# Kernel optimization log

Measured on AMD Instinct MI355X. Metric: run time of the kernel, lower is better.

The kernel has to match this reference:

```python
import math
import jax, jax.numpy as jnp
from jax import lax


D_MODEL = 1024
BATCH = 8
SEQ = 8192
DEPTH = 2

GRID_W = 64
CTX_LEN = 256
N_BRANCH = 4
BR_WIDTH = 256
MLA_HEADS = 4
MLA_NOPE = 64
MLA_ROPE = 32
MLA_V = 64
MLA_Q_LORA = 256
MLA_KV_LORA = 128
GMLP_GROUPS = 4
GMLP_CHUNK = 128
DIFF_HEADS = 4
DIFF_D = 32
DN_HEADS = 4
DN_DK = 64
DN_DV = 64
DN_CONV = 3
DN_CHUNK = 64

Q_BLOCK = 128
ROPE_BASE = 10000.0
LN_EPS = 1e-6
DEEPNORM_ALPHA = (2 * DEPTH) ** 0.25
DEEPNORM_BETA = (8 * DEPTH) ** -0.25

MLA_COLS = MLA_Q_LORA + MLA_KV_LORA + MLA_ROPE
GMLP_COLS = 2 * BR_WIDTH
DIFF_COLS = 3 * DIFF_HEADS * 2 * DIFF_D
DN_COLS = 3 * BR_WIDTH + 4 * DN_HEADS
GATE_COLS = N_BRANCH * BR_WIDTH
IN_COLS = MLA_COLS + GMLP_COLS + DIFF_COLS + DN_COLS + GATE_COLS
IN_SPLITS = [MLA_COLS, MLA_COLS + GMLP_COLS, MLA_COLS + GMLP_COLS + DIFF_COLS,
             MLA_COLS + GMLP_COLS + DIFF_COLS + DN_COLS]


def layer_norm(x):
    xf = x.astype(jnp.float32)
    mu = jnp.mean(xf, -1, keepdims=True)
    var = jnp.mean(jnp.square(xf - mu), -1, keepdims=True)
    return ((xf - mu) * lax.rsqrt(var + LN_EPS)).astype(x.dtype)


def rms_norm(x, g):
    xf = x.astype(jnp.float32)
    return (xf * lax.rsqrt(jnp.mean(xf * xf, -1, keepdims=True) + LN_EPS)).astype(x.dtype) * g


def l2_normalize(x):
    xf = x.astype(jnp.float32)
    return (xf * lax.rsqrt(jnp.sum(xf * xf, -1, keepdims=True) + LN_EPS)).astype(x.dtype)


def axial_angles(n, rot_dim):
    rows = n // GRID_W
    row = jnp.repeat(jnp.arange(rows, dtype=jnp.float32), GRID_W)
    col = jnp.tile(jnp.arange(GRID_W, dtype=jnp.float32), rows)
    axis_dim = rot_dim // 2
    inv_freq = ROPE_BASE ** (-jnp.arange(0, axis_dim, 2, dtype=jnp.float32) / axis_dim)
    return row[:, None] * inv_freq, col[:, None] * inv_freq


def rope_1d(x, ang):
    cos = jnp.cos(ang)[None, :, None, :].astype(x.dtype)
    sin = jnp.sin(ang)[None, :, None, :].astype(x.dtype)
    x1, x2 = jnp.split(x, 2, axis=-1)
    return jnp.concatenate([x1 * cos - x2 * sin, x2 * cos + x1 * sin], -1)


def rope_2d(x, angles):
    ang_row, ang_col = angles
    xr, xc = jnp.split(x, 2, axis=-1)
    return jnp.concatenate([rope_1d(xr, ang_row), rope_1d(xc, ang_col)], -1)


def sweep_query_blocks(fn, *qs):
    b, t = qs[0].shape[:2]
    nb = t // Q_BLOCK
    blocks = tuple(jnp.swapaxes(q.reshape(b, nb, Q_BLOCK, *q.shape[2:]), 0, 1) for q in qs)
    out = lax.map(lambda blk: fn(*blk), blocks)
    return jnp.swapaxes(out, 0, 1).reshape(b, t, *out.shape[3:])


def softmax_probs(q, k, scale):
    s = jnp.einsum('bqhd,bkhd->bhqk', q, k).astype(jnp.float32) * scale
    return jax.nn.softmax(s, axis=-1)


def mla_project(p, q_norm, w_uq, kv_norm, w_ukv, angles):
    b, t = p.shape[:2]
    cq, ckv, kr = jnp.split(p, [MLA_Q_LORA, MLA_Q_LORA + MLA_KV_LORA], -1)
    q = (rms_norm(cq, q_norm) @ w_uq).reshape(b, t, MLA_HEADS, MLA_NOPE + MLA_ROPE)
    q_nope, q_rope = jnp.split(q, [MLA_NOPE], -1)
    kv = (rms_norm(ckv, kv_norm) @ w_ukv).reshape(b, t, MLA_HEADS, MLA_NOPE + MLA_V)
    k_nope, v = jnp.split(kv, [MLA_NOPE], -1)
    kr = kr[:, :, None, :]
    if angles is not None:
        q_rope = rope_2d(q_rope, angles)
        kr = rope_2d(kr, angles)
    q = jnp.concatenate([q_nope, q_rope], -1)
    k = jnp.concatenate([k_nope, jnp.broadcast_to(kr, (b, t, MLA_HEADS, MLA_ROPE))], -1)
    return q, k, v


def mla_branch(px, pc, angles, q_norm, w_uq, kv_norm, w_ukv, need_ctx):
    b, t = px.shape[:2]
    qx, kx, vx = mla_project(px, q_norm, w_uq, kv_norm, w_ukv, angles)
    qc, kc, vc = mla_project(pc, q_norm, w_uq, kv_norm, w_ukv, None)
    scale = (MLA_NOPE + MLA_ROPE) ** -0.5

    def attend(k, v):
        def block(qb):
            p = softmax_probs(qb, k, scale).astype(v.dtype)
            return jnp.einsum('bhqk,bkhd->bqhd', p, v)
        return block

    k_all = jnp.concatenate([kx, kc], 1)
    v_all = jnp.concatenate([vx, vc], 1)
    yx = sweep_query_blocks(attend(k_all, v_all), qx).reshape(b, t, BR_WIDTH)
    yc = sweep_query_blocks(attend(kc, vc), qc).reshape(b, pc.shape[1], BR_WIDTH) if need_ctx else None
    return yx, yc


def gmlp_branch(p, ln_g, w_s, b_s):
    b, t = p.shape[:2]
    z = jax.nn.gelu(p)
    u, v = jnp.split(z, 2, -1)
    v = layer_norm(v) * ln_g
    v = v.reshape(b, t // GMLP_CHUNK, GMLP_CHUNK, GMLP_GROUPS, BR_WIDTH // GMLP_GROUPS)
    v = jnp.einsum('gpq,bnqgc->bnpgc', w_s, v) + b_s.T[:, :, None]
    return u * v.reshape(b, t, BR_WIDTH)


def diff_project(p, angles):
    b, t = p.shape[:2]
    q, k, v = jnp.split(p, [2 * DIFF_HEADS * DIFF_D, 4 * DIFF_HEADS * DIFF_D], -1)
    q = q.reshape(b, t, DIFF_HEADS, 2, DIFF_D)
    k = k.reshape(b, t, DIFF_HEADS, 2, DIFF_D)
    q1, q2, k1, k2 = q[..., 0, :], q[..., 1, :], k[..., 0, :], k[..., 1, :]
    if angles is not None:
        q1, q2, k1, k2 = (rope_2d(a, angles) for a in (q1, q2, k1, k2))
    return q1, q2, k1, k2, v.reshape(b, t, DIFF_HEADS, 2 * DIFF_D)


def diff_branch(px, pc, angles, lq1, lk1, lq2, lk2, norm_g, lam_init, need_ctx):
    b, t = px.shape[:2]
    lam = (jnp.exp(jnp.sum((lq1 * lk1).astype(jnp.float32)))
           - jnp.exp(jnp.sum((lq2 * lk2).astype(jnp.float32))) + lam_init)
    scale = DIFF_D ** -0.5
    q1x, q2x, k1x, k2x, vx = diff_project(px, angles)
    q1c, q2c, k1c, k2c, vc = diff_project(pc, None)

    def attend(k1, k2, v):
        def block(q1b, q2b):
            p = softmax_probs(q1b, k1, scale) - lam * softmax_probs(q2b, k2, scale)
            return jnp.einsum('bhqk,bkhd->bqhd', p.astype(v.dtype), v)
        return block

    def finish(o):
        return (rms_norm(o, norm_g) * (1.0 - lam_init)).reshape(o.shape[0], o.shape[1], BR_WIDTH)

    k1_all = jnp.concatenate([k1x, k1c], 1)
    k2_all = jnp.concatenate([k2x, k2c], 1)
    v_all = jnp.concatenate([vx, vc], 1)
    yx = finish(sweep_query_blocks(attend(k1_all, k2_all, v_all), q1x, q2x))
    yc = finish(sweep_query_blocks(attend(k1c, k2c, vc), q1c, q2c)) if need_ctx else None
    return yx, yc


def short_conv(x, w):
    t = x.shape[1]
    pad = DN_CONV // 2
    xp = jnp.pad(x, ((0, 0), (pad, pad), (0, 0)))
    y = xp[:, 0:t] * w[0]
    for i in range(1, DN_CONV):
        y = y + xp[:, i:i + t] * w[i]
    return y


def dn_prep(p, conv_w, a_log, dt_bias):
    b, t = p.shape[:2]
    qkv, a, bb = jnp.split(p, [3 * BR_WIDTH, 3 * BR_WIDTH + 2 * DN_HEADS], -1)
    qkv = jax.nn.silu(short_conv(qkv, conv_w))
    q, k, v = jnp.split(qkv, 3, -1)
    q = l2_normalize(q.reshape(b, t, DN_HEADS, DN_DK)) * (DN_DK ** -0.5)
    k = l2_normalize(k.reshape(b, t, DN_HEADS, DN_DK))
    v = v.reshape(b, t, DN_HEADS, DN_DV)
    a = a.reshape(b, t, 2, DN_HEADS).astype(jnp.float32)
    bb = bb.reshape(b, t, 2, DN_HEADS).astype(jnp.float32)
    g = -jnp.exp(a_log.astype(jnp.float32)) * jax.nn.softplus(a + dt_bias.astype(jnp.float32))
    beta = jax.nn.sigmoid(bb)
    return q, k, v, g, beta


def gated_delta_chunked(q, k, v, g, beta, s0):
    b, t, h, _ = q.shape
    dv = v.shape[-1]
    n = t // DN_CHUNK

    def chunked(a):
        a = a.astype(jnp.float32).reshape(b, n, DN_CHUNK, h, *a.shape[3:])
        return jnp.moveaxis(a, (1, 3), (0, 2))

    qc, kc, vc, gc, bc = chunked(q), chunked(k), chunked(v), chunked(g), chunked(beta)
    gam = jnp.cumsum(gc, -1)
    idx = jnp.arange(DN_CHUNK)
    incl = idx[:, None] >= idx[None, :]
    strict = idx[:, None] > idx[None, :]
    decay = jnp.exp(jnp.where(incl, gam[..., :, None] - gam[..., None, :], -jnp.inf))
    kb = kc * bc[..., None]
    a_mat = jnp.where(strict, jnp.einsum('nbhid,nbhjd->nbhij', kb, kc) * decay, 0.0)
    m = a_mat + jnp.eye(DN_CHUNK, dtype=jnp.float32)
    u = lax.linalg.triangular_solve(m, vc * bc[..., None], left_side=True, lower=True, unit_diagonal=True)
    w = lax.linalg.triangular_solve(m, kb * jnp.exp(gam)[..., None], left_side=True, lower=True,
                                    unit_diagonal=True)
    qk = jnp.where(incl, jnp.einsum('nbhid,nbhjd->nbhij', qc, kc) * decay, 0.0)
    q_dec = qc * jnp.exp(gam)[..., None]
    k_dec = kc * jnp.exp(gam[..., -1:] - gam)[..., None]
    last = jnp.exp(gam[..., -1])

    def step(s, xs):
        u_i, w_i, qk_i, qd_i, kd_i, last_i = xs
        v_new = u_i - jnp.einsum('bhcd,bhde->bhce', w_i, s)
        o_i = jnp.einsum('bhcd,bhde->bhce', qd_i, s) + jnp.einsum('bhij,bhje->bhie', qk_i, v_new)
        s = s * last_i[..., None, None] + jnp.einsum('bhcd,bhce->bhde', kd_i, v_new)
        return s, o_i

    s, o = lax.scan(step, s0.astype(jnp.float32), (u, w, qk, q_dec, k_dec, last))
    o = jnp.moveaxis(o, (0, 2), (1, 3)).reshape(b, t, h, dv)
    return o, s


def run_direction(q, k, v, g, beta, s0, d):
    if d == 0:
        return gated_delta_chunked(q, k, v, g[:, :, 0], beta[:, :, 0], s0)
    fl = lambda a: jnp.flip(a, 1)
    o, s = gated_delta_chunked(fl(q), fl(k), fl(v), fl(g[:, :, 1]), fl(beta[:, :, 1]), s0)
    return fl(o), s


def deltanet_branch(px, pc, conv_w, a_log, dt_bias, norm_g, need_ctx):
    b, t = px.shape[:2]
    qx, kx, vx, gx, bx = dn_prep(px, conv_w, a_log, dt_bias)
    qc, kc, vc, gcx, bcx = dn_prep(pc, conv_w, a_log, dt_bias)
    s0 = jnp.zeros((b, DN_HEADS, DN_DK, DN_DV), jnp.float32)
    oc_f, sc_f = run_direction(qc, kc, vc, gcx, bcx, s0, 0)
    oc_b, sc_b = run_direction(qc, kc, vc, gcx, bcx, s0, 1)
    ox_f, _ = run_direction(qx, kx, vx, gx, bx, sc_f, 0)
    ox_b, _ = run_direction(qx, kx, vx, gx, bx, sc_b, 1)

    def finish(o):
        return rms_norm(o.astype(px.dtype), norm_g).reshape(o.shape[0], o.shape[1], BR_WIDTH)

# ... rest of the reference not shown
```

## Files before the change

### kernel.hip

```cpp
#include <hip/hip_runtime.h>
#include <hip/hip_cooperative_groups.h>
#include <cstdio>
#include <cstdint>
namespace cg = cooperative_groups;
#ifndef EXP_ATTN2
#define EXP_ATTN2 0
#endif
#ifndef EXP_SCAN2
#define EXP_SCAN2 0
#endif
#ifndef EXP_DNL2
#define EXP_DNL2 0
#endif
#ifndef EXP_SYNC
#define EXP_SYNC 0
#endif
#ifndef EXP_WIN2
#define EXP_WIN2 0
#endif
#ifndef EXP_ROWS2
#define EXP_ROWS2 0
#endif
#ifndef EXP_GATE2
#define EXP_GATE2 0
// ... 272 lines not shown
__device__ __forceinline__ float shx(float v, int lane, int m) { return __int_as_float(__builtin_amdgcn_ds_bpermute((lane ^ m) << 2, __float_as_int(v))); }
template <int CTRL> __device__ __forceinline__ float dppf(float v) { return __int_as_float(__builtin_amdgcn_update_dpp(0, __float_as_int(v), CTRL, 0xf, 0xf, true)); }
__device__ __forceinline__ float gsum16(float v, int lane) { v += dppf<0xB1>(v); v += dppf<0x4E>(v); v += dppf<0x141>(v); v += dppf<0x140>(v); return v; }
__device__ __forceinline__ float wsum(float v, int lane) { v = gsum16(v, lane); v += shx(v, lane, 16); v += shx(v, lane, 32); return v; }
__device__ __forceinline__ float siluf(float x) { return x * __builtin_amdgcn_rcpf(1.0f + __expf(-x)); }
__device__ __forceinline__ float sigmf(float x) { return __builtin_amdgcn_rcpf(1.0f + __expf(-x)); }
__device__ __forceinline__ float gelu_tanh(float x) { const float u = 0.7978845608028654f * (x + 0.044715f * x * x * x); const float e = __expf(2.0f * u); const float th = 1.0f - 2.0f * __builtin_amdgcn_rcpf(1.0f + e); return 0.5f * x * (1.0f + th); }

struct RowInfo { int b; int t; bool isctx; };
__device__ __forceinline__ RowInfo row_info(int hf, int r) {
    RowInfo ri;
    if (r < RX) { ri.b = hf * HB + (r >> 13); ri.t = r & (SEQ - 1); ri.isctx = false; }
    else { const int rc = r - RX; ri.b = hf * HB + (rc >> 8); ri.t = rc & (CL - 1); ri.isctx = true; }
    return ri;
}
__device__ __forceinline__ const GAS float* row_src(const LAS Params& P, int l, const RowInfo& ri) {
    if (!ri.isctx) return (l == 0 ? P.in[I_X] : P.out) + ((size_t)ri.b * SEQ + ri.t) * DM;
    return (l == 0 ? P.in[I_CTX] : (const GAS float*)(P.ws + WS_CTX1)) + ((size_t)ri.b * CL + ri.t) * DM;
}
__device__ __forceinline__ GAS float* row_dst(const LAS Params& P, const RowInfo& ri) {
    if (!ri.isctx) return P.out + ((size_t)ri.b * SEQ + ri.t) * DM;
    return (GAS float*)(P.ws + WS_CTX1) + ((size_t)ri.b * CL + ri.t) * DM;
}

__device__ __forceinline__ int win_src_col(int np) {
    if (np < 416) return np;
    if (np < 432) return 2464 + (np - 416);
    if (np < 512) return -1;
    if (np < 1024) return 416 + (np - 512);
    if (np < 1792) return 928 + (np - 1024);
    if (np < 2560) return 1696 + (np - 1792);
    return 2480 + (np - 2560);
}
__device__ __forceinline__ void transpose_tile(const GAS float* src, int N, int K, GAS bf16_t* dst, int n0, int k0, int kind, int nlim, LAS float* sc, int tid) {
#pragma unroll
    for (int i = 0; i < 8; ++i) {
        const int kk = (tid >> 6) + 8 * i, nn = tid & 63, np = n0 + nn;
        int scol = np; if (kind == 0) scol = win_src_col(np); else if (kind == 2 && np >= nlim) scol = -1;
        sc[nn * 65 + kk] = scol >= 0 ? src[(size_t)(k0 + kk) * N + scol] : 0.f;
    }
    __syncthreads();
#pragma unroll
    for (int i = 0; i < 8; ++i) {
        const int nn = (tid >> 6) + 8 * i, kk = tid & 63;
        dst[(size_t)(n0 + nn) * K + k0 + kk] = f2bf(sc[nn * 65 + kk]);
    }
    __syncthreads();
}

__device__ __forceinline__ void phase0(const LAS Params& P, LAS unsigned char* lds) {
    const int tid = otid(); LAS float* sc = (LAS float*)lds;
    const int G = ogrid(), c = obid();
    constexpr int J0 = 2 * 56 * 16, J1 = 2 * 4 * 16 * 16, J2 = 2 * 4 * 16 * 4, J3 = 2 * 16 * 16, J4 = 2 * 8 * 4, J5 = 2 * 8 * 2;
    constexpr int JT = J0 + J1 + J2 + J3 + J4 + J5;
    for (int j = c; j < JT; j += G) {
        int q = j;
        if (q < J0) { const int l = q / (56 * 16), r = q % (56 * 16), nt = r / 16, kt = r % 16;
            transpose_tile(P.in[I_WIN] + (size_t)l * DM * 3504, 3504, 1024, (GAS bf16_t*)(P.ws + WS_WIN) + (size_t)l * NIN * 1024, nt * 64, kt * 64, 0, 0, sc, tid); continue; }
        q -= J0;
        if (q < J1) { const int li = q / 256, r = q % 256, nt = r / 16, kt = r % 16;
            transpose_tile(P.in[I_WGATE] + (size_t)li * DM * DM, 1024, 1024, (GAS bf16_t*)(P.ws + WS_WG) + (size_t)li * DM * DM, nt * 64, kt * 64, 1, 0, sc, tid); continue; }
        q -= J1;
        if (q < J2) { const int li = q / 64, r = q % 64, nt = r / 4, kt = r % 4;
            transpose_tile(P.in[I_WBR] + (size_t)li * 256 * DM, 1024, 256, (GAS bf16_t*)(P.ws + WS_WBR) + (size_t)li * DM * 256, nt * 64, kt * 64, 1, 0, sc, tid); continue; }
        q -= J2;
        if (q < J3) { const int l = q / 256, r = q % 256, nt = r / 16, kt = r % 16;
            transpose_tile(P.in[I_WOUT] + (size_t)l * DM * DM, 1024, 1024, (GAS bf16_t*)(P.ws + WS_WOUT) + (size_t)l * DM * DM, nt * 64, kt * 64, 1, 0, sc, tid); continue; }
        q -= J3;
        if (q < J4) { const int l = q / 32, r = q % 32, nt = r / 4, kt = r % 4;
            transpose_tile(P.in[I_WUQ] + (size_t)l * 256 * 384, 384, 256, (GAS bf16_t*)(P.ws + WS_WUQ) + (size_t)l * 512 * 256, nt * 64, kt * 64, 2, 384, sc, tid); continue; }
        q -= J4;
        { const int l = q / 16, r = q % 16, nt = r / 2, kt = r % 2;
            transpose_tile(P.in[I_WUKV] + (size_t)l * 128 * 512, 512, 128, (GAS bf16_t*)(P.ws + WS_WUKV) + (size_t)l * 512 * 128, nt * 64, kt * 64, 1, 0, sc, tid); }
    }
    const int gt = c * NTH + tid, gs = G * NTH;
    for (int i = gt; i < 2 * 4 * 128 * 128; i += gs) ((GAS bf16_t*)(P.ws + WS_WS))[i] = f2bf(P.in[I_GWS][i]);
    for (int i = gt; i < SEQ * 16; i += gs) {
        const int t = i >> 4, k = i & 15, half = k >> 3, jj = k & 7;
        const float inv = powf(10000.0f, -(float)(2 * jj) / 16.0f);
        const float pos = half == 0 ? (float)(t >> 6) : (float)(t & 63);
        const float ang = pos * inv; float sn, cs; sincosf(ang, &sn, &cs);
        ((GAS float*)(P.ws + WS_ROPE))[i] = cs; ((GAS float*)(P.ws + WS_ROPE))[SEQ * 16 + i] = sn;
    }
    for (int u = c; u < 2 * 48; u += G) {
        const int l = u / 48, n = (u % 48) * 64 + (tid & 63), kq = tid >> 6;
        float acc[9];
#pragma unroll
        for (int j = 0; j < 9; ++j) acc[j] = 0.f;
        const GAS float* wm = P.in[I_WMOD] + (size_t)l * DM * 3072;
        for (int k = kq * 128; k < kq * 128 + 128; ++k) {
            const float w = wm[(size_t)k * 3072 + n];
#pragma unroll
            for (int j = 0; j < 9; ++j) { const float cv = j < 8 ? P.in[I_C][j * DM + k] : P.in[I_CCTX][k]; acc[j] += siluf(cv) * w; }
        }
        __syncthreads();
#pragma unroll
        for (int j = 0; j < 9; ++j) sc[(kq * 9 + j) * 64 + (tid & 63)] = acc[j];
        __syncthreads();
        for (int o = tid; o < 9 * 64; o += NTH) { const int j = o / 64, nn = o % 64; float s = 0.f;
#pragma unroll
            for (int q8 = 0; q8 < 8; ++q8) s += sc[(q8 * 9 + j) * 64 + nn];
            const int ng = (u % 48) * 64 + nn;
            ((GAS float*)(P.ws + WS_MOD))[((size_t)l * 9 + j) * 3072 + ng] = s + P.in[I_BMOD][l * 3072 + ng]; }
        __syncthreads();
    }
}

__device__ __forceinline__ void phase_h(const LAS Params& P, int l, int hf) {
    const int lane = otid() & 63, gw = obid() * 8 + (otid() >> 6), gs = ogrid() * 8;
    GAS bf16_t* H = (GAS bf16_t*)(P.ws + WS_H);
    if (gw >= RH) return;
    f32x4 v[4], vn[4];
    { const RowInfo ri = row_info(hf, gw); const GAS float* xr = row_src(P, l, ri);
#pragma unroll
      for (int i = 0; i < 4; ++i) v[i] = *(const GAS f32x4*)(xr + 256 * i + 4 * lane); }
    for (int r = gw; r < RH; r += gs) {
        const RowInfo ri = row_info(hf, r);
        { const int rn = r + gs < RH ? r + gs : r; const RowInfo rin = row_info(hf, rn); const GAS float* xn = row_src(P, l, rin);
#pragma unroll
          for (int i = 0; i < 4; ++i) vn[i] = *(const GAS f32x4*)(xn + 256 * i + 4 * lane); }
        const GAS float* md = (const GAS float*)(P.ws + WS_MOD) + ((size_t)l * 9 + (ri.isctx ? 8 : ri.b)) * 3072;
        float s = 0.f;
#pragma unroll
        for (int i = 0; i < 4; ++i) s += (v[i][0] + v[i][1]) + (v[i][2] + v[i][3]);
        const float mu = wsum(s, lane) * (1.0f / 1024.0f); float q = 0.f;
#pragma unroll
        for (int i = 0; i < 4; ++i) { const f32x4 d = v[i] - mu; q += (d[0] * d[0] + d[1] * d[1]) + (d[2] * d[2] + d[3] * d[3]); }
        const float rstd = rsqrtf(wsum(q, lane) * (1.0f / 1024.0f) + LN_EPS);
#pragma unroll
        for (int i = 0; i < 4; ++i) { const int cb = 256 * i + 4 * lane;
            const f32x4 sh = *(const GAS f32x4*)(md + cb), scv = *(const GAS f32x4*)(md + 1024 + cb);
            const f32x4 h = (v[i] - mu) * rstd * (scv + 1.0f) + sh;
            u32x2 w; w.x = pk2(h[0], h[1]); w.y = pk2(h[2], h[3]);
            *(GAS u32x2*)(H + (size_t)r * DM + cb) = w; }
#pragma unroll
        for (int i = 0; i < 4; ++i) v[i] = vn[i];
    }
}

struct EpiWin {
    static constexpr bool PERM = true, AFTER_DRAIN = false;
    GAS unsigned char* ws;
    __device__ __forceinline__ void operator()(const f32x4 (&acc)[2][2][4][2], const Unit& u, int wr, int wc, int fr, int fq) const {
        { const int t_ = otid(); wr = t_ >> 8; wc = (t_ >> 6) & 3; fr = t_ & 15; fq = (t_ >> 4) & 3; }
        GAS bf16_t* base; int ldc, colt;
        if (u.pn < 2) { base = (GAS bf16_t*)(ws + WS_PA); ldc = 512; colt = u.pn * 256; }
        else if (u.pn < 4) { base = (GAS bf16_t*)(ws + WS_PB); ldc = 512; colt = (u.pn - 2) * 256; }
        else if (u.pn < 7) { base = (GAS bf16_t*)(ws + WS_PC); ldc = 768; colt = (u.pn - 4) * 256; }
        else if (u.pn < 10) { base = (GAS bf16_t*)(ws + WS_PD); ldc = 768; colt = (u.pn - 7) * 256; }
        else { base = (GAS bf16_t*)(ws + WS_PG); ldc = 1024; colt = (u.pn - 10) * 256; }
        const int row0 = u.pm * 256 + wr * 64 + fr, col0 = colt + wc * 32 + 8 * fq;
#pragma unroll
        for (int ai = 0; ai < 2; ++ai)
#pragma unroll
            for (int m = 0; m < 4; ++m) { GAS bf16_t* rowp = base + (size_t)(row0 + ai * 128 + m * 16) * ldc + col0;
#pragma unroll
                for (int bj = 0; bj < 2; ++bj) { const f32x4 v0 = acc[ai][bj][m][0], v1 = acc[ai][bj][m][1]; u32x4 w;
                    w.x = cvt_pk_bf16(v0[0], v0[1]); w.y = cvt_pk_bf16(v0[2], v0[3]); w.z = cvt_pk_bf16(v1[0], v1[1]); w.w = cvt_pk_bf16(v1[2], v1[3]);
                    *(GAS u32x4*)(rowp + bj * 128) = w; } }
    }
};
struct EpiPlain {
    static constexpr bool PERM = true, AFTER_DRAIN = false;
    GAS bf16_t* O; int ldc;
    __device__ __forceinline__ void operator()(const f32x4 (&acc)[2][2][4][2], const Unit& u, int wr, int wc, int fr, int fq) const {
        { const int t_ = otid(); wr = t_ >> 8; wc = (t_ >> 6) & 3; fr = t_ & 15; fq = (t_ >> 4) & 3; }
        const int row0 = u.pm * 256 + wr * 64 + fr, col0 = u.pn * 256 + wc * 32 + 8 * fq;
#pragma unroll
        for (int ai = 0; ai < 2; ++ai)
#pragma unroll
            for (int m = 0; m < 4; ++m) { GAS bf16_t* rowp = O + (size_t)(row0 + ai * 128 + m * 16) * ldc + col0;
#pragma unroll
                for (int bj = 0; bj < 2; ++bj) { const f32x4 v0 = acc[ai][bj][m][0], v1 = acc[ai][bj][m][1]; u32x4 w;
                    w.x = cvt_pk_bf16(v0[0], v0[1]); w.y = cvt_pk_bf16(v0[2], v0[3]); w.z = cvt_pk_bf16(v1[0], v1[1]); w.w = cvt_pk_bf16(v1[2], v1[3]);
                    *(GAS u32x4*)(rowp + bj * 128) = w; } }
    }
// ... 422 lines not shown
        for (int kt2 = kt0; kt2 + 2 < kt1; kt2 += 2) {
            __syncthreads(); ATT_X(0); ATT_LSTORE(1, kregB, vregB); ATT_GLOAD(kt2 + 3, kregB, vregB); __syncthreads(); ATT_Y(kt2);
            __syncthreads(); ATT_X(1); ATT_LSTORE(0, kregA, vregA); ATT_GLOAD(kt2 + 4, kregA, vregA); __syncthreads(); ATT_Y(kt2 + 1); }
        __syncthreads(); ATT_X(0); ATT_LSTORE(1, kregB, vregB); ATT_GLOAD(kt1 + 1, kregB, vregB); __syncthreads(); ATT_Y(kt1 - 2);
        __syncthreads(); ATT_X(1); __syncthreads(); ATT_Y(kt1 - 1);
    }
#undef ATT_X
#undef ATT_Y
    const float lt = lrun + shx(lrun, lane, 32); const float inv = 1.0f / lt;
    O[0] *= inv; O[1] *= inv;
    __syncthreads();
#undef ATT_REBASE
#undef ATT_GLOAD
#undef ATT_LSTORE
}

__device__ __forceinline__ void attn_unit(const LAS Params& P, LAS unsigned char* lds, int l, int hf, int kind, int bl, int head, int qb, bool isctx) {
    const int r0 = isctx ? RX + bl * CL : bl * SEQ + qb * 256; const int tq0 = qb * 256;
#define ATT_EPI_COORDS asm volatile("" ::: "memory"); const int lane = otid() & 63, wid = otid() >> 6, r32 = lane & 31, hh = lane >> 5; const GAS bf16_t* PG = (const GAS bf16_t*)(P.ws + WS_PG); const size_t row = (size_t)(r0 + 32 * wid + r32);
    if (kind == 0) {
        f32x16 O[2]; attn_pass<false>(P, lds, bl, head, 0, r0, isctx, tq0, O);
        ATT_EPI_COORDS
        GAS bf16_t* Y0 = (GAS bf16_t*)(P.ws + WS_Y);
#pragma unroll
        for (int dt = 0; dt < 2; ++dt)
#pragma unroll
            for (int rg = 0; rg < 4; ++rg) { const int d0 = 32 * dt + 8 * rg + 4 * hh; const u32x2 gw = *(const GAS u32x2*)(PG + row * 1024 + head * 64 + d0);
                u32x2 o; o.x = pk2(O[dt][4 * rg] * siluf(lo2f(gw.x)), O[dt][4 * rg + 1] * siluf(hi2f(gw.x))); o.y = pk2(O[dt][4 * rg + 2] * siluf(lo2f(gw.y)), O[dt][4 * rg + 3] * siluf(hi2f(gw.y)));
                *(GAS u32x2*)(Y0 + row * 256 + head * 64 + d0) = o; }
    } else {
        f32x16 O1[2], O2[2];
        int lq = l; asm volatile("" : "+s"(lq));
        const float lam_init = 0.8f - 0.6f * __expf(-0.3f * (float)lq);
        attn_pass<true>(P, lds, bl, head, 0, r0, isctx, tq0, O1);
        attn_pass<true>(P, lds, bl, head, 1, r0, isctx, tq0, O2);
        ATT_EPI_COORDS
        float d1 = 0.f, d2 = 0.f; if (lane < 32) { d1 = P.in[I_LQ1][l * 32 + lane] * P.in[I_LK1][l * 32 + lane]; d2 = P.in[I_LQ2][l * 32 + lane] * P.in[I_LK2][l * 32 + lane]; }
        const float lam = __expf(wsum(d1, lane)) - __expf(wsum(d2, lane)) + lam_init;
        float ss = 0.f;
#pragma unroll
        for (int dt = 0; dt < 2; ++dt)
#pragma unroll
            for (int i = 0; i < 16; ++i) { const float o = O1[dt][i] - lam * O2[dt][i]; O1[dt][i] = o; ss += o * o; }
        ss += shx(ss, lane, 32);
        const float rs = rsqrtf(ss * (1.0f / 64.0f) + LN_EPS) * (1.0f - lam_init);
        GAS bf16_t* Y2 = (GAS bf16_t*)(P.ws + WS_Y) + (size_t)2 * RH * 256;
#pragma unroll
        for (int dt = 0; dt < 2; ++dt)
#pragma unroll
            for (int rg = 0; rg < 4; ++rg) { const int d0 = 32 * dt + 8 * rg + 4 * hh; const u32x2 gw = *(const GAS u32x2*)(PG + row * 1024 + 512 + head * 64 + d0);
                const f32x4 ng = *(const GAS f32x4*)(P.in[I_DNORM] + l * 64 + d0);
                u32x2 o; o.x = pk2(O1[dt][4 * rg] * rs * ng[0] * siluf(lo2f(gw.x)), O1[dt][4 * rg + 1] * rs * ng[1] * siluf(hi2f(gw.x)));
                o.y = pk2(O1[dt][4 * rg + 2] * rs * ng[2] * siluf(lo2f(gw.y)), O1[dt][4 * rg + 3] * rs * ng[3] * siluf(hi2f(gw.y)));
                *(GAS u32x2*)(Y2 + row * 256 + head * 64 + d0) = o; }
    }
}

#undef ATT_EPI_COORDS
__device__ __forceinline__ void phase_attn(const LAS Params& P, LAS unsigned char* lds, int l, int hf, bool need_ctx, int ctr_off, bool do_scan = true) {
    if (do_scan && obid() < 32) dn_scan_wg(P, lds, obid());
#if EXP_SCAN2
    if (obid() < 32) { __syncthreads(); dn_scan_wg(P, lds, obid()); }
#endif
    const int q0 = obid() & 7;
    const int nper = 128 + (need_ctx ? 4 : 0);
    LAS int* su = (LAS int*)(lds + LDS_BYTES - 64);
    for (int dq = 0; dq < 8; ++dq) { const int q = (q0 + dq) & 7;
        for (;;) {
            __syncthreads();
            if (otid() == 0) { const unsigned long long cb = (unsigned long long)(GAS unsigned*)(P.ws + WS_CTR); const unsigned lo_ = __builtin_amdgcn_readfirstlane((unsigned)cb), hi_ = __builtin_amdgcn_readfirstlane((unsigned)(cb >> 32));
                unsigned* cp = (unsigned*)(((unsigned long long)hi_ << 32) | lo_) + ctr_off + q * 16; su[0] = (int)atomicAdd(cp, 1u); }
            __syncthreads();
            const int v = su[0];
            if (v >= nper) break;
            if (v < 128) { const int g = q + 8 * (v >> 5), kind = g < 16 ? 1 : 0, w = g & 15; attn_unit(P, lds, l, hf, kind, w >> 2, w & 3, v & 31, false); }
            else { const int g = q + 8 * (v - 128), kind = g < 16 ? 1 : 0, w = g & 15; attn_unit(P, lds, l, hf, kind, w >> 2, w & 3, 0, true); }
        } }
}

__device__ __forceinline__ void phase_dn_finish(const LAS Params& P, int l, int nrows) {
    const int lane = otid() & 63, gw = obid() * 8 + (otid() >> 6), gs = ogrid() * 8;
    const GAS bf16_t* OF = (const GAS bf16_t*)(P.ws + WS_OF); const GAS bf16_t* OB = (const GAS bf16_t*)(P.ws + WS_OB); const GAS bf16_t* PG = (const GAS bf16_t*)(P.ws + WS_PG);
    GAS bf16_t* Y3 = (GAS bf16_t*)(P.ws + WS_Y) + (size_t)3 * RH * 256;
    for (int r = gw; r < nrows; r += gs) {
        const u32x2 a = *(const GAS u32x2*)(OF + (size_t)r * 256 + 4 * lane), b = *(const GAS u32x2*)(OB + (size_t)r * 256 + 4 * lane), gw4 = *(const GAS u32x2*)(PG + (size_t)r * 1024 + 768 + 4 * lane);
        float o[4] = {lo2f(a.x) + lo2f(b.x), hi2f(a.x) + hi2f(b.x), lo2f(a.y) + lo2f(b.y), hi2f(a.y) + hi2f(b.y)};
        const float rs = rsqrtf(gsum16(o[0] * o[0] + o[1] * o[1] + o[2] * o[2] + o[3] * o[3], lane) * (1.0f / 64.0f) + LN_EPS);
        const f32x4 ng = *(const GAS f32x4*)(P.in[I_DNNORM] + l * 64 + ((4 * lane) & 63));
        u32x2 w; w.x = pk2(o[0] * rs * ng[0] * siluf(lo2f(gw4.x)), o[1] * rs * ng[1] * siluf(hi2f(gw4.x))); w.y = pk2(o[2] * rs * ng[2] * siluf(lo2f(gw4.y)), o[3] * rs * ng[3] * siluf(hi2f(gw4.y)));
        *(GAS u32x2*)(Y3 + (size_t)r * 256 + 4 * lane) = w;
    }
}

__device__ __forceinline__ void phase_ln_out(const LAS Params& P, int l, int hf, int nrows) {
    const int lane = otid() & 63, gw = obid() * 8 + (otid() >> 6), gs = ogrid() * 8;
    if (gw >= nrows) return;
    f32x4 v[4], vn[4];
    { const RowInfo ri = row_info(hf, gw); const GAS float* xr = row_dst(P, ri);
#pragma unroll
      for (int i = 0; i < 4; ++i) v[i] = *(const GAS f32x4*)(xr + 256 * i + 4 * lane); }
    for (int r = gw; r < nrows; r += gs) {
        const RowInfo ri = row_info(hf, r); GAS float* xr = row_dst(P, ri);
        { const int rn = r + gs < nrows ? r + gs : r; const RowInfo rin = row_info(hf, rn); const GAS float* xn = row_dst(P, rin);
#pragma unroll
          for (int i = 0; i < 4; ++i) vn[i] = *(const GAS f32x4*)(xn + 256 * i + 4 * lane); }
        float s = 0.f;
#pragma unroll
        for (int i = 0; i < 4; ++i) s += (v[i][0] + v[i][1]) + (v[i][2] + v[i][3]);
        const float mu = wsum(s, lane) * (1.0f / 1024.0f); float q = 0.f;
#pragma unroll
        for (int i = 0; i < 4; ++i) { const f32x4 d = v[i] - mu; q += (d[0] * d[0] + d[1] * d[1]) + (d[2] * d[2] + d[3] * d[3]); }
        const float rstd = rsqrtf(wsum(q, lane) * (1.0f / 1024.0f) + LN_EPS);
#pragma unroll
        for (int i = 0; i < 4; ++i) { const int cb = 256 * i + 4 * lane; const f32x4 g = *(const GAS f32x4*)(P.in[I_LNG] + l * DM + cb), bb = *(const GAS f32x4*)(P.in[I_LNB] + l * DM + cb);
            *(GAS f32x4*)(xr + cb) = (v[i] - mu) * rstd * g + bb; }
#pragma unroll
        for (int i = 0; i < 4; ++i) v[i] = vn[i];
    }
}

#define XB_TMO      128
#define XB_XCNT(j)  (256  + 64 * (j))
#define XB_XSUB(j)  (1280 + 64 * (j))
#define XB_XGEN(j)  (2304 + 64 * (j))
#define XB_TOP      3328
#define XB_TOPGEN   3392
#define XCD_BAR_WORDS 3456
#define XB_SPIN_CAP (1u << 18)

__device__ __forceinline__ unsigned xb_ld(unsigned* p)              { return __hip_atomic_load(p, __ATOMIC_RELAXED, __HIP_MEMORY_SCOPE_AGENT); }
__device__ __forceinline__ unsigned xb_add(unsigned* p, unsigned v) { return __hip_atomic_fetch_add(p, v, __ATOMIC_RELAXED, __HIP_MEMORY_SCOPE_AGENT); }
__device__ __forceinline__ unsigned xb_xcc_id() { return (unsigned)__builtin_amdgcn_s_getreg((3 << 11) | 20) & 0xFu; }
#define XB_SPIN(cond, bar) do { unsigned _sp = 0; while (cond) { __builtin_amdgcn_s_sleep(1); \
    if ((++_sp & 255u) == 0u) { if (xb_ld(&(bar)[XB_TMO])) break; if (_sp > XB_SPIN_CAP) { atomicAdd(&(bar)[XB_TMO], 1u); break; } } } } while (0)

struct XcdBarrier {
    unsigned* bar; unsigned x;
    volatile LAS unsigned* st;
};

__device__ __forceinline__ XcdBarrier xcd_barrier_post(unsigned* bar, volatile LAS unsigned* st) {
    XcdBarrier b; b.bar = bar; b.x = xb_xcc_id(); b.st = st;
    if (threadIdx.x == 0) (void)xb_add(&bar[XB_XCNT(b.x)], 1u);
    return b;
}
__device__ __forceinline__ void xcd_barrier_complete(unsigned* bar, unsigned x, unsigned& nloc, unsigned& nx) {
    const unsigned G = gridDim.x * gridDim.y * gridDim.z;
    unsigned sum, cnt, mine, sp = 0u;
    for (;;) {
        sum = 0u; cnt = 0u; mine = 0u;
#pragma unroll
        for (unsigned j = 0; j < 16; ++j) { const unsigned c = xb_ld(&bar[XB_XCNT(j)]); sum += c; cnt += (c > 0u) ? 1u : 0u; mine = (j == x) ? c : mine; }
        if (sum == G) break;
        __builtin_amdgcn_s_sleep(1);
        if ((++sp & 255u) == 0u) { if (xb_ld(&bar[XB_TMO])) break; if (sp > XB_SPIN_CAP) { atomicAdd(&bar[XB_TMO], 1u); break; } }
    }
    nloc = mine > 0u ? mine : 1u; nx = cnt > 0u ? cnt : 1u;
}

__device__ __forceinline__ void xcd_barrier(const XcdBarrier& b) {
    asm volatile("s_waitcnt vmcnt(0)" ::: "memory");
    __syncthreads();
    if (threadIdx.x == 0) {
        unsigned* bar = b.bar;
        __builtin_amdgcn_s_waitcnt(0);
        unsigned nloc = b.st[0], nx = b.st[1];
        if (nloc == 0u) { xcd_barrier_complete(bar, b.x, nloc, nx); b.st[0] = nloc; b.st[1] = nx; }
        const unsigned old = xb_add(&bar[XB_XSUB(b.x)], 1u);
        const unsigned gen = old / nloc;
        if (old + 1u == (gen + 1u) * nloc) {
            __builtin_amdgcn_fence(__ATOMIC_RELEASE, "agent");
            asm volatile("s_waitcnt vmcnt(0)" ::: "memory");
            const unsigned og = xb_add(&bar[XB_TOP], 1u);
            const unsigned tg = og / nx;
            if (og + 1u == (tg + 1u) * nx) xb_add(&bar[XB_TOPGEN], 1u);
            else XB_SPIN(xb_ld(&bar[XB_TOPGEN]) == tg, bar);
            __builtin_amdgcn_fence(__ATOMIC_ACQUIRE, "agent");
            xb_add(&bar[XB_XGEN(b.x)], 1u);
            asm volatile("s_waitcnt vmcnt(0)" ::: "memory");
        } else {
            XB_SPIN(xb_ld(&bar[XB_XGEN(b.x)]) == gen, bar);
            __builtin_amdgcn_fence(__ATOMIC_ACQUIRE, "agent");
            asm volatile("s_waitcnt vmcnt(0)" ::: "memory");
        }
    }
    __syncthreads();
}

constexpr int CW_BAR = 8192;
__device__ __forceinline__ void grid_bar(const LAS Params& P, LAS unsigned char* lds) {
    XcdBarrier b; b.bar = (unsigned*)(P.ws + WS_CTR) + CW_BAR; b.x = xb_xcc_id(); b.st = (volatile LAS unsigned*)(lds + LDS_BYTES - 32);
    xcd_barrier(b);
}
__global__ void __launch_bounds__(NTH, 2) fwd_megakernel(HostParams Pk) {
    LAS unsigned char* lds0 = (LAS unsigned char*)lds_raw;
    { const unsigned hw = __builtin_amdgcn_s_getreg((5 << 11) | 4) & 63u; if ((threadIdx.x & 63) == 0) ((LAS int*)lds0)[LDS_WIDTAB / 4 + hw] = (int)(threadIdx.x >> 6); }
    __syncthreads();
    cg::grid_group grid = cg::this_grid();
    LAS Params* PL = (LAS Params*)(lds0 + LDS_BYTES - 512);
    if (threadIdx.x < sizeof(Params) / 8) ((LAS unsigned long long*)PL)[threadIdx.x] = ((const GAS unsigned long long*)&Pk)[threadIdx.x];
    __syncthreads();
    const LAS Params& P0 = *PL;
    if (threadIdx.x < 2) ((volatile LAS unsigned*)(lds0 + LDS_BYTES - 32))[threadIdx.x] = 0u;
    __syncthreads();
    (void)xcd_barrier_post((unsigned*)(P0.ws + WS_CTR) + CW_BAR, (volatile LAS unsigned*)(lds0 + LDS_BYTES - 32));
    phase0(P0, lds0);
    grid.sync();
#pragma unroll 1
    for (int it = 0; it < 2 * NLAYER; ++it) {
        int l = it >> 1, hf = it & 1; asm volatile("" : "+s"(l), "+s"(hf));
        LAS unsigned char* lds = lds0; asm volatile("" : "+s"(lds));
        const LAS Params& P = *(LAS Params*)(lds + LDS_BYTES - 512);
        const bool need_ctx = l < NLAYER - 1;
        {
            phase_h(P, l, hf);
            grid_bar(P, lds);
#if EXP_SYNC
            for (int q = 0; q < 10; ++q) grid_bar(P, lds);
#endif
            { Gemm g{(const bf16_t*)(P.ws + WS_H), (const bf16_t*)(P.ws + WS_WIN) + (size_t)l * NIN * 1024, RH, NIN, 1024}; StaticOrder S; S.init(RH, NIN, ogrid(), obid()); EpiWin E{P.ws};
              pg8::gemm_phase<EpiWin, StaticOrder, true, true>(lds, g, S, E);
#if EXP_WIN2
              __syncthreads(); pg8::gemm_phase<EpiWin, StaticOrder, true, true>(lds, g, S, E);
#endif
 }
            grid_bar(P, lds);
            phase_prep_rows(P, l, hf);
            phase_gmlp(P, l, hf, lds, need_ctx);
#if EXP_ROWS2
            phase_prep_rows(P, l, hf, false);
            phase_gmlp(P, l, hf, lds, need_ctx);
            phase_h(P, l, hf);
#endif
            grid_bar(P, lds);
            { Gemm g{(const bf16_t*)(P.ws + WS_CQN), (const bf16_t*)(P.ws + WS_WUQ) + (size_t)l * 512 * 256, RH, 512, 256}; StaticOrder S; S.init(RH, 512, ogrid(), obid()); EpiPlain E{(GAS bf16_t*)(P.ws + WS_Q), 512};
              pg8::gemm_phase<EpiPlain, StaticOrder, true, true>(lds, g, S, E); }
            { Gemm g{(const bf16_t*)(P.ws + WS_CKVN), (const bf16_t*)(P.ws + WS_WUKV) + (size_t)l * 512 * 128, RH, 512, 128}; StaticOrder S; S.init(RH, 512, ogrid(), obid()); EpiPlain E{(GAS bf16_t*)(P.ws + WS_KV), 512};
              pg8::gemm_phase<EpiPlain, StaticOrder, true, true>(lds, g, S, E); }
            __syncthreads();
            phase_dn_local(P, hf, lds);
#if EXP_DNL2
            __syncthreads(); phase_dn_local(P, hf, lds);
#endif
            grid_bar(P, lds);
            phase_attn(P, lds, l, hf, need_ctx, (l * 2 + hf) * 512);
            grid_bar(P, lds);
#if EXP_ATTN2
            phase_attn(P, lds, l, hf, need_ctx, (l * 2 + hf) * 512 + 256, false);
            grid_bar(P, lds);
#endif
            const int mrows = need_ctx ? RH : RX;
            phase_dn_finish(P, l, mrows);
#if EXP_ROWS2
            phase_dn_finish(P, l, mrows);
#endif
#pragma unroll 1
            for (int i8 = 0; i8 < (EXP_GATE2 ? 8 : 4); ++i8) { const int i = i8 & 3;
                { Gemm g{(const bf16_t*)(P.ws + WS_Y) + (size_t)i * RH * 256, (const bf16_t*)(P.ws + WS_WBR) + ((size_t)l * 4 + i) * 1024 * 256, mrows, 1024, 256}; StaticOrder S; S.init(mrows, 1024, ogrid(), obid());
                  EpiPlain E{(GAS bf16_t*)(P.ws + WS_BI), 1024};
                  pg8::gemm_phase<EpiPlain, StaticOrder, true, true>(lds, g, S, E); }
                grid_bar(P, lds);
                { Gemm g{(const bf16_t*)(P.ws + WS_H), (const bf16_t*)(P.ws + WS_WG) + ((size_t)l * 4 + i) * 1024 * 1024, mrows, 1024, 1024}; StaticOrder S; S.init(mrows, 1024, ogrid(), obid());
                  EpiGate E{(const GAS bf16_t*)(P.ws + WS_BI), (GAS bf16_t*)(P.ws + WS_ACC), i == 0 ? 1 : 0};
                  pg8::gemm_phase<EpiGate, StaticOrder, true, true>(lds, g, S, E); }
                grid_bar(P, lds);
            }
            { Gemm g{(const bf16_t*)(P.ws + WS_ACC), (const bf16_t*)(P.ws + WS_WOUT) + (size_t)l * 1024 * 1024, mrows, 1024, 1024}; StaticOrder S; S.init(mrows, 1024, ogrid(), obid());
              EpiOut E{l == 0 ? P.in[I_X] : P.out, l == 0 ? P.in[I_CTX] : (const GAS float*)(P.ws + WS_CTX1), P.out, (GAS float*)(P.ws + WS_CTX1), (const GAS float*)(P.ws + WS_MOD) + (size_t)l * 9 * 3072, hf};
              pg8::gemm_phase<EpiOut, StaticOrder, true, true>(lds, g, S, E); }
            grid_bar(P, lds);
            phase_ln_out(P, l, hf, mrows);
        }
    }
}

extern "C" void kernel_launch(void* const* d_in, const int* in_sizes, int n_in, void* d_out, int out_size, void* d_ws, size_t ws_size, hipStream_t stream) {
    static int grid_blocks = 0;
    if (!grid_blocks) {
        int dev = 0, cus = 0, per_cu = 0;
        (void)hipGetDevice(&dev);
        (void)hipDeviceGetAttribute(&cus, hipDeviceAttributeMultiprocessorCount, dev);
        (void)hipFuncSetAttribute((const void*)fwd_megakernel, hipFuncAttributeMaxDynamicSharedMemorySize, LDS_BYTES);
        (void)hipOccupancyMaxActiveBlocksPerMultiprocessor(&per_cu, fwd_megakernel, NTH, LDS_BYTES);
        if (per_cu < 1) per_cu = 1;
        grid_blocks = cus * 1;
    }
    HostParams p{};
    for (int i = 0; i < 28; ++i) p.in[i] = (const float*)d_in[i];
    p.out = (float*)d_out; p.ws = (unsigned char*)d_ws;
    (void)hipMemsetAsync(d_ws, 0, 64 * 1024, stream);
    void* args[] = {&p};
    hipError_t e = hipLaunchCooperativeKernel((void*)fwd_megakernel, dim3(grid_blocks), dim3(NTH), args, LDS_BYTES, stream);
    if (e != hipSuccess) fprintf(stderr, "cooperative launch failed: %s (grid %d)\n", hipGetErrorString(e), grid_blocks);
}
```

Before: 10.03 ms.

## Reorder layer/half loop and fuse post-LN with next layer's adaLN input

The loop over (layer, half) is reordered so each half of the rows runs through both layers back to back. The first layer's output LayerNorm now also computes the second layer's adaLN-modulated bf16 input H in the same pass, so the separate phase_h read of the latent stream is skipped for layer 1. Running both layers on one half in sequence may also keep that half's activations resident in cache. Two smaller changes ride along: the SiLU of the conditioning vectors is precomputed into LDS for the modulation matmul, and the DeltaNet finish loop prefetches the next row and hoists its norm-weight load. The reorder assumes layer 1 on one half does not need context rows produced while processing the other half, which is a correctness risk.

```diff
diff --git a/kernel.hip b/kernel.hip
--- a/kernel.hip
+++ b/kernel.hip
@@ -378,16 +378,19 @@
         const float ang = pos * inv; float sn, cs; sincosf(ang, &sn, &cs);
         ((GAS float*)(P.ws + WS_ROPE))[i] = cs; ((GAS float*)(P.ws + WS_ROPE))[SEQ * 16 + i] = sn;
     }
+    LAS float* ssl = sc + 8 * 9 * 64;
+    if (c < 2 * 48) { for (int i = tid; i < 9 * DM; i += NTH) { const int j = i >> 10, k = i & (DM - 1); const float cv = j < 8 ? P.in[I_C][j * DM + k] : P.in[I_CCTX][k]; ssl[i] = siluf(cv); } __syncthreads(); }
     for (int u = c; u < 2 * 48; u += G) {
         const int l = u / 48, n = (u % 48) * 64 + (tid & 63), kq = tid >> 6;
         float acc[9];
 #pragma unroll
         for (int j = 0; j < 9; ++j) acc[j] = 0.f;
         const GAS float* wm = P.in[I_WMOD] + (size_t)l * DM * 3072;
+#pragma unroll 8
         for (int k = kq * 128; k < kq * 128 + 128; ++k) {
             const float w = wm[(size_t)k * 3072 + n];
 #pragma unroll
-            for (int j = 0; j < 9; ++j) { const float cv = j < 8 ? P.in[I_C][j * DM + k] : P.in[I_CCTX][k]; acc[j] += siluf(cv) * w; }
+            for (int j = 0; j < 9; ++j) acc[j] += ssl[j * DM + k] * w;
         }
         __syncthreads();
 #pragma unroll
@@ -976,13 +979,17 @@
     const int lane = otid() & 63, gw = obid() * 8 + (otid() >> 6), gs = ogrid() * 8;
     const GAS bf16_t* OF = (const GAS bf16_t*)(P.ws + WS_OF); const GAS bf16_t* OB = (const GAS bf16_t*)(P.ws + WS_OB); const GAS bf16_t* PG = (const GAS bf16_t*)(P.ws + WS_PG);
     GAS bf16_t* Y3 = (GAS bf16_t*)(P.ws + WS_Y) + (size_t)3 * RH * 256;
+    if (gw >= nrows) return;
+    u32x2 a = *(const GAS u32x2*)(OF + (size_t)gw * 256 + 4 * lane), b = *(const GAS u32x2*)(OB + (size_t)gw * 256 + 4 * lane), gw4 = *(const GAS u32x2*)(PG + (size_t)gw * 1024 + 768 + 4 * lane);
+    const f32x4 ng = *(const GAS f32x4*)(P.in[I_DNNORM] + l * 64 + ((4 * lane) & 63));
     for (int r = gw; r < nrows; r += gs) {
-        const u32x2 a = *(const GAS u32x2*)(OF + (size_t)r * 256 + 4 * lane), b = *(const GAS u32x2*)(OB + (size_t)r * 256 + 4 * lane), gw4 = *(const GAS u32x2*)(PG + (size_t)r * 1024 + 768 + 4 * lane);
+        const int rn = r + gs < nrows ? r + gs : r;
+        const u32x2 an = *(const GAS u32x2*)(OF + (size_t)rn * 256 + 4 * lane), bn = *(const GAS u32x2*)(OB + (size_t)rn * 256 + 4 * lane), gn = *(const GAS u32x2*)(PG + (size_t)rn * 1024 + 768 + 4 * lane);
         float o[4] = {lo2f(a.x) + lo2f(b.x), hi2f(a.x) + hi2f(b.x), lo2f(a.y) + lo2f(b.y), hi2f(a.y) + hi2f(b.y)};
         const float rs = rsqrtf(gsum16(o[0] * o[0] + o[1] * o[1] + o[2] * o[2] + o[3] * o[3], lane) * (1.0f / 64.0f) + LN_EPS);
-        const f32x4 ng = *(const GAS f32x4*)(P.in[I_DNNORM] + l * 64 + ((4 * lane) & 63));
         u32x2 w; w.x = pk2(o[0] * rs * ng[0] * siluf(lo2f(gw4.x)), o[1] * rs * ng[1] * siluf(hi2f(gw4.x))); w.y = pk2(o[2] * rs * ng[2] * siluf(lo2f(gw4.y)), o[3] * rs * ng[3] * siluf(hi2f(gw4.y)));
         *(GAS u32x2*)(Y3 + (size_t)r * 256 + 4 * lane) = w;
+        a = an; b = bn; gw4 = gn;
     }
 }
 
@@ -1008,6 +1015,46 @@
 #pragma unroll
         for (int i = 0; i < 4; ++i) { const int cb = 256 * i + 4 * lane; const f32x4 g = *(const GAS f32x4*)(P.in[I_LNG] + l * DM + cb), bb = *(const GAS f32x4*)(P.in[I_LNB] + l * DM + cb);
             *(GAS f32x4*)(xr + cb) = (v[i] - mu) * rstd * g + bb; }
+#pragma unroll
+        for (int i = 0; i < 4; ++i) v[i] = vn[i];
+    }
+}
+
+__device__ __forceinline__ void phase_ln_h(const LAS Params& P, int l, int hf) {
+    const int lane = otid() & 63, gw = obid() * 8 + (otid() >> 6), gs = ogrid() * 8;
+    GAS bf16_t* H = (GAS bf16_t*)(P.ws + WS_H);
+    if (gw >= RH) return;
+    f32x4 v[4], vn[4];
+    { const RowInfo ri = row_info(hf, gw); const GAS float* xr = row_dst(P, ri);
+#pragma unroll
+      for (int i = 0; i < 4; ++i) v[i] = *(const GAS f32x4*)(xr + 256 * i + 4 * lane); }
+    for (int r = gw; r < RH; r += gs) {
+        const RowInfo ri = row_info(hf, r); GAS float* xr = row_dst(P, ri);
+        { const int rn = r + gs < RH ? r + gs : r; const RowInfo rin = row_info(hf, rn); const GAS float* xn = row_dst(P, rin);
+#pragma unroll
+          for (int i = 0; i < 4; ++i) vn[i] = *(const GAS f32x4*)(xn + 256 * i + 4 * lane); }
+        float s = 0.f;
+#pragma unroll
+        for (int i = 0; i < 4; ++i) s += (v[i][0] + v[i][1]) + (v[i][2] + v[i][3]);
+        float mu = wsum(s, lane) * (1.0f / 1024.0f), q = 0.f;
+#pragma unroll
+        for (int i = 0; i < 4; ++i) { const f32x4 d = v[i] - mu; q += (d[0] * d[0] + d[1] * d[1]) + (d[2] * d[2] + d[3] * d[3]); }
+        float rstd = rsqrtf(wsum(q, lane) * (1.0f / 1024.0f) + LN_EPS);
+        s = 0.f;
+#pragma unroll
+        for (int i = 0; i < 4; ++i) { const int cb = 256 * i + 4 * lane; const f32x4 g = *(const GAS f32x4*)(P.in[I_LNG] + l * DM + cb), bb = *(const GAS f32x4*)(P.in[I_LNB] + l * DM + cb);
+            v[i] = (v[i] - mu) * rstd * g + bb; *(GAS f32x4*)(xr + cb) = v[i]; s += (v[i][0] + v[i][1]) + (v[i][2] + v[i][3]); }
+        mu = wsum(s, lane) * (1.0f / 1024.0f); q = 0.f;
+#pragma unroll
+        for (int i = 0; i < 4; ++i) { const f32x4 d = v[i] - mu; q += (d[0] * d[0] + d[1] * d[1]) + (d[2] * d[2] + d[3] * d[3]); }
+        rstd = rsqrtf(wsum(q, lane) * (1.0f / 1024.0f) + LN_EPS);
+        const GAS float* md = (const GAS float*)(P.ws + WS_MOD) + ((size_t)(l + 1) * 9 + (ri.isctx ? 8 : ri.b)) * 3072;
+#pragma unroll
+        for (int i = 0; i < 4; ++i) { const int cb = 256 * i + 4 * lane;
+            const f32x4 sh = *(const GAS f32x4*)(md + cb), scv = *(const GAS f32x4*)(md + 1024 + cb);
+            const f32x4 h = (v[i] - mu) * rstd * (scv + 1.0f) + sh;
+            u32x2 w; w.x = pk2(h[0], h[1]); w.y = pk2(h[2], h[3]);
+            *(GAS u32x2*)(H + (size_t)r * DM + cb) = w; }
 #pragma unroll
         for (int i = 0; i < 4; ++i) v[i] = vn[i];
     }
@@ -1102,12 +1149,12 @@
     grid.sync();
 #pragma unroll 1
     for (int it = 0; it < 2 * NLAYER; ++it) {
-        int l = it >> 1, hf = it & 1; asm volatile("" : "+s"(l), "+s"(hf));
+        int l = it & 1, hf = it >> 1; asm volatile("" : "+s"(l), "+s"(hf));
         LAS unsigned char* lds = lds0; asm volatile("" : "+s"(lds));
         const LAS Params& P = *(LAS Params*)(lds + LDS_BYTES - 512);
         const bool need_ctx = l < NLAYER - 1;
         {
-            phase_h(P, l, hf);
+            if (l == 0) phase_h(P, l, hf);
             grid_bar(P, lds);
 #if EXP_SYNC
             for (int q = 0; q < 10; ++q) grid_bar(P, lds);
@@ -1163,7 +1210,7 @@
               EpiOut E{l == 0 ? P.in[I_X] : P.out, l == 0 ? P.in[I_CTX] : (const GAS float*)(P.ws + WS_CTX1), P.out, (GAS float*)(P.ws + WS_CTX1), (const GAS float*)(P.ws + WS_MOD) + (size_t)l * 9 * 3072, hf};
               pg8::gemm_phase<EpiOut, StaticOrder, true, true>(lds, g, S, E); }
             grid_bar(P, lds);
-            phase_ln_out(P, l, hf, mrows);
+            if (l == 0) phase_ln_h(P, l, hf); else phase_ln_out(P, l, hf, mrows);
         }
     }
 }
```

Measured after the change: 9.961 ms. Within noise of the previous version (-0.6%).
